# Optimization experiments

Hardware: AMD Instinct MI355X
Metric: run time of the kernel (lower is better)

Reference implementation:

```python
"""Hybrid decoder residual block (Griffin-style gated parallel merge).

Inputs:  x (BATCH, SEQ, D_MODEL) float32, mem (BATCH, MEM_LEN, D_MODEL) float32, plus parameters.
Output:  (BATCH, SEQ, D_MODEL).

Per layer:
  h = RMSNorm(x)
  one combined input projection h @ w_in, columns partitioned into:
    [A: q | k | v] sliding-window GQA (window 128) with per-head sinks and a shared T5 relative bias
    [B: q,k,v (short causal conv + SiLU) | z | beta | alpha] chunked gated DeltaNet
    [M: q] 4-head cross-attention into the memory tokens
    [gate_A | gate_B | gate_M] per-channel sigmoid merge gates (D_MODEL each)
  y = sum_i sigmoid(gate_i) * (branch_i @ w_br_i);  x = x + y @ w_o
  x = x + SwiGLU(RMSNorm(x))
final RMSNorm.
"""
import math
import jax, jax.numpy as jnp
from jax import lax

D_MODEL = 4096
BATCH = 2
SEQ = 8192
DEPTH = 1

MEM_LEN = 256
A_HEADS = 32
A_KV_HEADS = 4
A_HEAD_DIM = 64
WINDOW = 128
BLOCK = 128
N_BUCKETS = 32
MAX_DISTANCE = 128
B_HEADS = 16
B_DK = 128
B_DV = 128
CONV_W = 4
CHUNK = 64
M_HEADS = 4
M_HEAD_DIM = 128
D_FF = -(-8 * D_MODEL // (3 * 256)) * 256

A_Q = A_HEADS * A_HEAD_DIM
A_KV = A_KV_HEADS * A_HEAD_DIM
B_QK = B_HEADS * B_DK
B_V = B_HEADS * B_DV
B_CONV = 2 * B_QK + B_V
M_Q = M_HEADS * M_HEAD_DIM
IN_SIZES = (A_Q, A_KV, A_KV, B_CONV, B_V, B_HEADS, B_HEADS, M_Q, D_MODEL, D_MODEL, D_MODEL)
N_IN = sum(IN_SIZES)
EPS = 1e-6
NEG = -1e30


def rms_norm(x, g):
    xf = x.astype(jnp.float32)
    y = xf * lax.rsqrt(jnp.mean(xf * xf, axis=-1, keepdims=True) + EPS)
    return (y * g.astype(jnp.float32)).astype(x.dtype)


def l2_norm(x):
    return x * lax.rsqrt(jnp.sum(x * x, axis=-1, keepdims=True) + EPS)


def split_cols(t, sizes):
    out = []
    off = 0
    for n in sizes:
        out.append(t[..., off:off + n])
        off += n
    return out


def t5_bucket(n):
    max_exact = N_BUCKETS // 2
    nf = jnp.maximum(n, 1).astype(jnp.float32)
    large = max_exact + (jnp.log(nf / max_exact) / math.log(MAX_DISTANCE / max_exact)
                         * (N_BUCKETS - max_exact)).astype(jnp.int32)
    large = jnp.minimum(large, N_BUCKETS - 1)
    return jnp.where(n < max_exact, n, large)


def swa_sink_attention(q, k, v, sink, rel_bias):
    bsz, s_len = q.shape[0], q.shape[1]
    nb = s_len // BLOCK
    grp = A_HEADS // A_KV_HEADS
    qb = q.reshape(bsz, nb, BLOCK, A_KV_HEADS, grp, A_HEAD_DIM)
    kb = k.reshape(bsz, nb, BLOCK, A_KV_HEADS, A_HEAD_DIM)
    vb = v.reshape(bsz, nb, BLOCK, A_KV_HEADS, A_HEAD_DIM)

    def with_prev(t):
        prev = jnp.pad(t[:, :-1], ((0, 0), (1, 0), (0, 0), (0, 0), (0, 0)))
        return jnp.concatenate([prev, t], axis=2)

    kw, vw = with_prev(kb), with_prev(vb)
    s = jnp.einsum('bnqhgd,bnkhd->bnhgqk', qb, kw).astype(jnp.float32) * (A_HEAD_DIM ** -0.5)
    qi = jnp.arange(BLOCK)[:, None]
    kj = jnp.arange(2 * BLOCK)[None, :]
    dist = qi + BLOCK - kj
    band = (dist >= 0) & (dist < WINDOW)
    exists = (jnp.arange(nb)[:, None, None] > 0) | (kj >= BLOCK)[None]
    mask = band[None] & exists
    bias = rel_bias[t5_bucket(jnp.maximum(dist, 0))].astype(jnp.float32)
    bias = bias.transpose(2, 0, 1).reshape(A_KV_HEADS, grp, BLOCK, 2 * BLOCK)
    s = jnp.where(mask[None, :, None, None], s + bias, NEG)
    sk = sink.astype(jnp.float32).reshape(A_KV_HEADS, grp)[:, :, None, None]
    m = jnp.maximum(jnp.max(s, axis=-1, keepdims=True), sk)
    p = jnp.exp(s - m)
    p = p / (jnp.sum(p, axis=-1, keepdims=True) + jnp.exp(sk - m))
    o = jnp.einsum('bnhgqk,bnkhd->bnqhgd', p.astype(v.dtype), vw)
    return o.reshape(bsz, s_len, A_Q)


def causal_conv(x, w):
    s_len = x.shape[1]
    xp = jnp.pad(x, ((0, 0), (CONV_W - 1, 0), (0, 0)))
    y = xp[:, 0:s_len] * w[0]
    for i in range(1, CONV_W):
        y = y + xp[:, i:i + s_len] * w[i]
    return y


def gated_delta_rule(q, k, v, g, beta):
    bsz, s_len, nh, dk = q.shape
    dv = v.shape[-1]
    n = s_len // CHUNK

    def chunk(t):
        return t.reshape(bsz, n, CHUNK, nh, -1).transpose(0, 3, 1, 2, 4)

    q, k, v = chunk(q), chunk(k), chunk(v)
    g = g.reshape(bsz, n, CHUNK, nh).transpose(0, 3, 1, 2)
    beta = beta.reshape(bsz, n, CHUNK, nh).transpose(0, 3, 1, 2)
    gc = jnp.cumsum(g, axis=-1)
    tri = jnp.tril(jnp.ones((CHUNK, CHUNK), dtype=bool))
    strict = jnp.tril(jnp.ones((CHUNK, CHUNK), dtype=bool), -1)
    decay = jnp.exp(jnp.where(tri, gc[..., :, None] - gc[..., None, :], -jnp.inf))
    kb = k * beta[..., None]
    a_mat = jnp.where(strict, jnp.einsum('bhncd,bhnsd->bhncs', kb, k) * decay, 0.0)
    rhs = jnp.concatenate([v * beta[..., None], kb * jnp.exp(gc)[..., None]], axis=-1)
    sol = lax.linalg.triangular_solve(a_mat + jnp.eye(CHUNK, dtype=a_mat.dtype), rhs,
                                      left_side=True, lower=True)
    u, w = sol[..., :dv], sol[..., dv:]
    att = jnp.where(tri, jnp.einsum('bhncd,bhnsd->bhncs', q, k) * decay, 0.0)

    def step(state, inp):
        q_c, k_c, u_c, w_c, att_c, gc_c = inp
        v_new = u_c - jnp.einsum('bhck,bhkv->bhcv', w_c, state)
        o_c = (jnp.einsum('bhck,bhkv->bhcv', q_c * jnp.exp(gc_c)[..., None], state)
               + jnp.einsum('bhcs,bhsv->bhcv', att_c, v_new))
        g_last = gc_c[..., -1:]
        state = (state * jnp.exp(g_last)[..., None]
                 + jnp.einsum('bhck,bhcv->bhkv', k_c * jnp.exp(g_last - gc_c)[..., None], v_new))
        return state, o_c

    xs = tuple(jnp.moveaxis(t, 2, 0) for t in (q, k, u, w, att, gc))
    state0 = jnp.zeros((bsz, nh, dk, dv), jnp.float32)
    _, o = lax.scan(step, state0, xs)
    return o.transpose(1, 0, 3, 2, 4).reshape(bsz, s_len, nh, dv)


def setup_inputs(seed: int = 0) -> dict:
    key = jax.random.key(seed)
    ks = jax.random.split(key, 24)
    f32 = jnp.float32

    def nrm(k, shape, fan_in):
        return jax.random.normal(k, shape, f32) * (fan_in ** -0.5)

    def gain(k, shape):
        return 1.0 + 0.02 * jax.random.normal(k, shape, f32)

    dt = jnp.exp(jax.random.uniform(ks[5], (DEPTH, B_HEADS), f32, math.log(1e-3), math.log(0.1)))
    return {
        'x': jax.random.normal(ks[0], (BATCH, SEQ, D_MODEL), f32),
        'mem': jax.random.normal(ks[1], (BATCH, MEM_LEN, D_MODEL), f32),
        'rel_bias': 0.1 * jax.random.normal(ks[2], (N_BUCKETS, A_HEADS), f32),
        'g_mix': gain(ks[3], (DEPTH, D_MODEL)),
        'w_in': nrm(ks[4], (DEPTH, D_MODEL, N_IN), D_MODEL),
        'conv_w': nrm(ks[6], (DEPTH, CONV_W, B_CONV), CONV_W),
        'a_log': jnp.log(jax.random.uniform(ks[7], (DEPTH, B_HEADS), f32, 1.0, 16.0)),
        'dt_bias': dt + jnp.log(-jnp.expm1(-dt)),
        'g_dn_out': gain(ks[8], (DEPTH, B_DV)),
        'sinks': 0.5 * jax.random.normal(ks[9], (DEPTH, A_HEADS), f32),
        'g_mem': gain(ks[10], (DEPTH, D_MODEL)),
        'w_mem_kv': nrm(ks[11], (DEPTH, D_MODEL, 2 * M_Q), D_MODEL),
        'w_br_a': nrm(ks[12], (DEPTH, A_Q, D_MODEL), A_Q),
        'w_br_b': nrm(ks[13], (DEPTH, B_V, D_MODEL), B_V),
        'w_br_m': nrm(ks[14], (DEPTH, M_Q, D_MODEL), M_Q),
        'w_o': nrm(ks[15], (DEPTH, D_MODEL, D_MODEL), D_MODEL),
        'g_ffn': gain(ks[16], (DEPTH, D_MODEL)),
        'w_ffn_in': nrm(ks[17], (DEPTH, D_MODEL, 2 * D_FF), D_MODEL),
        'w_ffn_out': nrm(ks[18], (DEPTH, D_FF, D_MODEL), D_FF),
        'g_final': gain(ks[19], (D_MODEL,)),
    }


def reference(x, mem, rel_bias, g_mix, w_in, conv_w, a_log, dt_bias, g_dn_out, sinks, g_mem,
              w_mem_kv, w_br_a, w_br_b, w_br_m, w_o, g_ffn, w_ffn_in, w_ffn_out, g_final):
    f32 = jnp.float32
    bsz, s_len, _ = x.shape
    for l in range(DEPTH):
        h = rms_norm(x, g_mix[l])
        proj = h @ w_in[l]
        a_q, a_k, a_v, b_qkv, b_z, b_b, b_a, m_q, gt_a, gt_b, gt_m = split_cols(proj, IN_SIZES)

        o_a = swa_sink_attention(a_q.reshape(bsz, s_len, A_HEADS, A_HEAD_DIM),
                                 a_k.reshape(bsz, s_len, A_KV_HEADS, A_HEAD_DIM),
                                 a_v.reshape(bsz, s_len, A_KV_HEADS, A_HEAD_DIM),
                                 sinks[l], rel_bias)

        qkv = jax.nn.silu(causal_conv(b_qkv, conv_w[l])).astype(f32)
        bq, bk, bv = split_cols(qkv, (B_QK, B_QK, B_V))
        bq = l2_norm(bq.reshape(bsz, s_len, B_HEADS, B_DK)) * (B_DK ** -0.5)
        bk = l2_norm(bk.reshape(bsz, s_len, B_HEADS, B_DK))
        bv = bv.reshape(bsz, s_len, B_HEADS, B_DV)
        beta = jax.nn.sigmoid(b_b.astype(f32))
        g = -jnp.exp(a_log[l].astype(f32)) * jax.nn.softplus(b_a.astype(f32) + dt_bias[l].astype(f32))
        o_b = gated_delta_rule(bq, bk, bv, g, beta)
        o_b = rms_norm(o_b, g_dn_out[l]) * jax.nn.silu(b_z.reshape(bsz, s_len, B_HEADS, B_DV).astype(f32))
        o_b = o_b.reshape(bsz, s_len, B_V).astype(x.dtype)

        mk, mv = split_cols(rms_norm(mem, g_mem[l]) @ w_mem_kv[l], (M_Q, M_Q))
        mk = mk.reshape(bsz, MEM_LEN, M_HEADS, M_HEAD_DIM)
        mv = mv.reshape(bsz, MEM_LEN, M_HEADS, M_HEAD_DIM)
        sm = jnp.einsum('bshd,bmhd->bhsm', m_q.reshape(bsz, s_len, M_HEADS, M_HEAD_DIM), mk)
        pm = jax.nn.softmax(sm.astype(f32) * (M_HEAD_DIM ** -0.5), axis=-1).astype(x.dtype)
        o_m = jnp.einsum('bhsm,bmhd->bshd', pm, mv).reshape(bsz, s_len, M_Q)

        y = (jax.nn.sigmoid(gt_a) * (o_a @ w_br_a[l])
             + jax.nn.sigmoid(gt_b) * (o_b @ w_br_b[l])
             + jax.nn.sigmoid(gt_m) * (o_m @ w_br_m[l]))
        x = x + y @ w_o[l]

        gate, up = split_cols(rms_norm(x, g_ffn[l]) @ w_ffn_in[l], (D_FF, D_FF))
        x = x + (jax.nn.silu(gate) * up) @ w_ffn_out[l]
    return rms_norm(x, g_final)
```

## Files before the change

kernel.hip:

```cpp
#include <hip/hip_runtime.h>
#include <cstdio>

#ifndef GEMM_MODE
#define GEMM_MODE 1
#endif
#ifndef MK_ONE_LAUNCH
#define MK_ONE_LAUNCH 1
#endif

#define LAS __attribute__((address_space(3)))
#define GAS __attribute__((address_space(1)))
typedef unsigned short bf16_t;
typedef short bf16x8 __attribute__((ext_vector_type(8)));
typedef float f32x4 __attribute__((ext_vector_type(4)));
typedef float f32x2 __attribute__((ext_vector_type(2)));
typedef unsigned u32x4 __attribute__((ext_vector_type(4)));
typedef unsigned u32x2 __attribute__((ext_vector_type(2)));

constexpr int DM = 4096, BATCH = 2, SEQ = 8192, M = BATCH * SEQ, MEMLEN = 256, MEMROWS = BATCH * MEMLEN;
constexpr int N_IN = 23584, NP_IN = 23808;
constexpr int DFF = 11008, KCAT = 4608;
constexpr int A_HEADS = 32, A_KVH = 4, A_HD = 64, WINDOW = 128;
constexpr int B_HEADS = 16, B_DK = 128;
constexpr int M_HEADS = 4, M_HD = 128;
// ... 119 lines not shown
        if (wr == 1) PG8_BAR;
        PG8_WAIT_V(4); PG8_BAR;
        PG8_STAGE(PG8_SB(1, 0), cB + kstep, voffB); PG8_STAGE(PG8_SA(1, 0), cA + kstep, voffA); PG8_STAGE(PG8_SB(1, 1), cB + hstepB + kstep, voffB);
        PG8_WAIT_V(6); PG8_BAR;
    }
    for (;;) {
        const bool has_next = S.next(ui + 1, nxt);
        const char* nA = has_next ? PG8_ATILE(nxt) : cA; const char* nB = has_next ? PG8_BTILE(nxt) : cB;
        for (int t = 0; t < nt; t += 2) {
            const bool last = (t == nt - 2);
            const char* a1 = cA + (size_t)(t + 1) * kstep;
            const char* a2 = last ? nA : cA + (size_t)(t + 2) * kstep; const char* b2 = last ? nB : cB + (size_t)(t + 2) * kstep;
            const char* a3 = a2 + kstep; const char* b3 = b2 + kstep;
            if (last && has_next) S.a_ready(nxt);
            if constexpr (Epi::HOOK) { if (t == Epi::H1 || t == Epi::H2) E.hook(acc, cur, t, wr, wc, fr, fq); }
            if constexpr (SP2 == 2) {
            PG8_LDB(B0, 0, 0); PG8_LDB(B1, 0, 1); PG8_SCHED; PG8_LDA(At, 0, 0);
            PG8_WAIT_V(6); PG8_WAIT_L(0); PG8_BAR; PG8_MMA(0, 0, At, B0); PG8_STAGE(PG8_SA(1, 1), a1 + hstepA, voffA); PG8_MMA(0, 1, At, B1); PG8_BAR; PG8_SCHED;
            PG8_LDA(At, 0, 1);
            PG8_WAIT_V(2); PG8_WAIT_L(0); PG8_BAR; PG8_MMA(1, 0, At, B0); PG8_STAGE(PG8_SB(0, 0), b2, voffB); PG8_STAGE(PG8_SB(0, 1), b2 + hstepB, voffB); PG8_STAGE(PG8_SA(0, 0), a2, voffA); PG8_MMA(1, 1, At, B1); PG8_BAR; PG8_SCHED;
            PG8_LDB(B0, 1, 0); PG8_LDB(B1, 1, 1); PG8_SCHED; PG8_LDA(At, 1, 0);
            PG8_WAIT_V(6); PG8_WAIT_L(0); PG8_BAR; PG8_MMA(0, 0, At, B0); PG8_STAGE(PG8_SA(0, 1), a2 + hstepA, voffA); PG8_MMA(0, 1, At, B1); PG8_BAR; PG8_SCHED;
            PG8_LDA(At, 1, 1);
            PG8_WAIT_V(2); PG8_WAIT_L(0); PG8_BAR; PG8_MMA(1, 0, At, B0); PG8_STAGE(PG8_SB(1, 0), b3, voffB); PG8_STAGE(PG8_SB(1, 1), b3 + hstepB, voffB); PG8_STAGE(PG8_SA(1, 0), a3, voffA); PG8_MMA(1, 1, At, B1); PG8_BAR; PG8_SCHED;
            } else if constexpr (SP2 == 1) {
            PG8_LDB(B0, 0, 0); PG8_LDB(B1, 0, 1); PG8_SCHED; PG8_LDA(At, 0, 0); PG8_STAGE(PG8_SA(1, 1), a1 + hstepA, voffA);
            PG8_WAIT_V(8); PG8_WAIT_L(0); PG8_BAR; PG8_MMA(0, 0, At, B0); PG8_MMA(0, 1, At, B1); PG8_BAR; PG8_SCHED;
            PG8_LDA(At, 0, 1); PG8_STAGE(PG8_SB(0, 0), b2, voffB); PG8_STAGE(PG8_SB(0, 1), b2 + hstepB, voffB); PG8_STAGE(PG8_SA(0, 0), a2, voffA);
            PG8_WAIT_V(8); PG8_WAIT_L(0); PG8_BAR; PG8_MMA(1, 0, At, B0); PG8_MMA(1, 1, At, B1); PG8_BAR; PG8_SCHED;
            PG8_LDB(B0, 1, 0); PG8_LDB(B1, 1, 1); PG8_SCHED; PG8_LDA(At, 1, 0); PG8_STAGE(PG8_SA(0, 1), a2 + hstepA, voffA);
            PG8_WAIT_V(8); PG8_WAIT_L(0); PG8_BAR; PG8_MMA(0, 0, At, B0); PG8_MMA(0, 1, At, B1); PG8_BAR; PG8_SCHED;
            PG8_LDA(At, 1, 1); PG8_STAGE(PG8_SB(1, 0), b3, voffB); PG8_STAGE(PG8_SB(1, 1), b3 + hstepB, voffB); PG8_STAGE(PG8_SA(1, 0), a3, voffA);
            PG8_WAIT_V(8); PG8_WAIT_L(0); PG8_BAR; PG8_MMA(1, 0, At, B0); PG8_MMA(1, 1, At, B1); PG8_BAR; PG8_SCHED;
            } else {
            PG8_LDB(B0, 0, 0); PG8_SCHED; PG8_LDA(At, 0, 0); PG8_STAGE(PG8_SA(1, 1), a1 + hstepA, voffA);
            PG8_WAIT_L(8); PG8_BAR; PG8_WAIT_L(0); PG8_MMA(0, 0, At, B0); PG8_BAR; PG8_SCHED;
            PG8_LDB(B1, 0, 1); PG8_STAGE(PG8_SB(0, 0), b2, voffB);
            PG8_BAR; PG8_WAIT_L(0); PG8_MMA(0, 1, At, B1); PG8_BAR;
            PG8_LDA(At, 0, 1); PG8_STAGE(PG8_SA(0, 0), a2, voffA);
            PG8_BAR; PG8_WAIT_L(0); PG8_MMA(1, 0, At, B0); PG8_BAR; PG8_SCHED;
            PG8_STAGE(PG8_SB(0, 1), b2 + hstepB, voffB);
            PG8_WAIT_V(6); PG8_BAR; PG8_MMA(1, 1, At, B1); PG8_BAR;
            PG8_LDB(B0, 1, 0); PG8_SCHED; PG8_LDA(At, 1, 0); PG8_STAGE(PG8_SA(0, 1), a2 + hstepA, voffA);
            PG8_WAIT_L(8); PG8_BAR; PG8_WAIT_L(0); PG8_MMA(0, 0, At, B0); PG8_BAR; PG8_SCHED;
            PG8_LDB(B1, 1, 1); PG8_STAGE(PG8_SB(1, 0), b3, voffB);
            PG8_BAR; PG8_WAIT_L(0); PG8_MMA(0, 1, At, B1); PG8_BAR;
            PG8_LDA(At, 1, 1); PG8_STAGE(PG8_SA(1, 0), a3, voffA);
            PG8_BAR; PG8_WAIT_L(0); PG8_MMA(1, 0, At, B0); PG8_BAR; PG8_SCHED;
            PG8_STAGE(PG8_SB(1, 1), b3 + hstepB, voffB);
            PG8_WAIT_V(6); PG8_BAR; PG8_MMA(1, 1, At, B1); PG8_BAR;
            }
        }
        if constexpr (ALIGN_EPI) { if (wr == 0) PG8_BAR; }
        E(acc, cur, wr, wc, fr, fq); S.done(cur);
        if (!has_next) break;
#pragma unroll
        for (int a = 0; a < 2; ++a)
#pragma unroll
            for (int b = 0; b < 2; ++b)
#pragma unroll
                for (int m = 0; m < 4; ++m)
#pragma unroll
                    for (int n = 0; n < 2; ++n) acc[a][b][m][n] = (f32x4){0.f, 0.f, 0.f, 0.f};
        cur = nxt; cA = nA; cB = nB; ++ui;
        if constexpr (ALIGN_EPI) { if (wr == 1) PG8_BAR; }
    }
    PG8_WAIT_V(0);
    if constexpr (!ALIGN_EPI) { if (wr == 0) PG8_BAR; }
    PG8_BAR;
#undef PG8_SA
#undef PG8_SB
#undef PG8_STAGE
#undef PG8_LDA
#undef PG8_LDB
#undef PG8_MMA
#undef PG8_WAIT_V
#undef PG8_WAIT_L
#undef PG8_BAR
#undef PG8_SCHED
#undef PG8_ATILE
#undef PG8_BTILE
}

struct EpiInProj {
    static constexpr bool PERM = true, HOOK = false; static constexpr int H1 = -1, H2 = -1;
    bf16_t* acat; bf16_t* kva; bf16_t* bqkv; bf16_t* gates; float* ba; bf16_t* mkv;
    __device__ __forceinline__ void hook(f32x4 (&)[2][2][4][2], const Unit&, int, int, int, int, int) {}
    __device__ __forceinline__ void operator()(const f32x4 (&acc)[2][2][4][2], const Unit& u, int wr, int wc, int fr, int fq) const {
        const int row0 = u.pm * BM + wr * 64 + fr;
        bf16_t* base; int ldc, colt; const int pn = u.pn;
        if (u.sel) { base = mkv; ldc = 1024; colt = pn * 256; }
        else if (pn < 8) { base = acat; ldc = KCAT; colt = pn * 256; }
        else if (pn < 10) { base = kva; ldc = 512; colt = (pn - 8) * 256; }
        else if (pn < 34) { base = bqkv; ldc = 6144; colt = (pn - 10) * 256; }
        else if (pn < 42) { base = acat; ldc = KCAT; colt = 2048 + (pn - 34) * 256; }
        else if (pn < 44) { base = acat; ldc = KCAT; colt = 4096 + (pn - 42) * 256; }
        else if (pn < 92) { base = gates; ldc = 12288; colt = (pn - 44) * 256; }
        else {
            if (wc == 0) {
#pragma unroll
                for (int ai = 0; ai < 2; ++ai)
#pragma unroll
                    for (int m = 0; m < 4; ++m) { float* rowp = ba + (size_t)(row0 + ai * HALF + m * 16) * 32 + 8 * fq;
                        *(f32x4*)(rowp) = acc[ai][0][m][0]; *(f32x4*)(rowp + 4) = acc[ai][0][m][1]; }
            }
            return;
        }
        const int col0 = colt + wc * 32 + 8 * fq; const bool tiled = (base == acat), isgate = (base == gates);
#pragma unroll
        for (int ai = 0; ai < 2; ++ai)
#pragma unroll
            for (int m = 0; m < 4; ++m) { const int r = row0 + ai * HALF + m * 16;
#pragma unroll
                for (int bj = 0; bj < 2; ++bj) { f32x4 v0 = acc[ai][bj][m][0], v1 = acc[ai][bj][m][1];
                    if (isgate) {
#pragma unroll
                        for (int j = 0; j < 4; ++j) { v0[j] = __builtin_amdgcn_rcpf(1.0f + __expf(-v0[j])); v1[j] = __builtin_amdgcn_rcpf(1.0f + __expf(-v1[j])); } }
                    u32x4 w; w.x = cvt_pk_bf16(v0[0], v0[1]); w.y = cvt_pk_bf16(v0[2], v0[3]); w.z = cvt_pk_bf16(v1[0], v1[1]); w.w = cvt_pk_bf16(v1[2], v1[3]);
                    bf16_t* p = tiled ? base + tiled_off(r, col0 + bj * HALF, KCAT / 64) : base + (size_t)r * ldc + col0 + bj * HALF;
                    *(u32x4*)p = w; } }
    }
};

struct EpiMerge {
    static constexpr bool PERM = true, HOOK = true; static constexpr int H1 = 32, H2 = 64;
    const bf16_t* gates; bf16_t* y;
    __device__ __forceinline__ void hook(f32x4 (&acc)[2][2][4][2], const Unit& u, int t, int wr, int wc, int fr, int fq) const {
        const char* gbase = (const char*)gates + ((size_t)(u.pm * BM + wr * 64) * 12288 + (size_t)(u.pn * BM + wc * 32) + (size_t)((t == H1) ? 0 : 4096)) * 2;
        const unsigned loff = (unsigned)(fr * 12288 + 8 * fq) * 2u;
#pragma unroll
        for (int ai = 0; ai < 2; ++ai) {
            u32x4 gp[4][2], gn[4][2];
#pragma unroll
            for (int m = 0; m < 4; ++m)
#pragma unroll
                for (int bj = 0; bj < 2; ++bj) { const char* p = gbase + ((size_t)(ai * HALF + m * 16) * 12288 + bj * HALF) * 2;
                    gp[m][bj] = *(const u32x4*)(p + loff); gn[m][bj] = *(const u32x4*)(p + 8192 + loff); }
            asm volatile("" ::: "memory");
#pragma unroll
            for (int m = 0; m < 4; ++m)
#pragma unroll
                for (int bj = 0; bj < 2; ++bj) {
#pragma unroll
                    for (int q = 0; q < 4; ++q) { const unsigned wp = gp[m][bj][q], wn = gn[m][bj][q];
                        const float r0 = bflo(wp) * __builtin_amdgcn_rcpf(bflo(wn)), r1 = bfhi(wp) * __builtin_amdgcn_rcpf(bfhi(wn));
                        acc[ai][bj][m][q >> 1][(q & 1) * 2] *= r0; acc[ai][bj][m][q >> 1][(q & 1) * 2 + 1] *= r1; } }
            asm volatile("" ::: "memory");
        }
    }
    __device__ __forceinline__ void operator()(const f32x4 (&acc)[2][2][4][2], const Unit& u, int wr, int wc, int fr, int fq) const {
        const int row0 = u.pm * BM + wr * 64 + fr, col0 = u.pn * BM + wc * 32 + 8 * fq;
#pragma unroll
        for (int ai = 0; ai < 2; ++ai) {
            u32x4 gm[4][2];
#pragma unroll
            for (int m = 0; m < 4; ++m)
#pragma unroll
                for (int bj = 0; bj < 2; ++bj) gm[m][bj] = *(const u32x4*)(gates + (size_t)(row0 + ai * HALF + m * 16) * 12288 + 8192 + col0 + bj * HALF);
            asm volatile("" ::: "memory");
#pragma unroll
            for (int m = 0; m < 4; ++m) { const size_t r = (size_t)(row0 + ai * HALF + m * 16);
#pragma unroll
                for (int bj = 0; bj < 2; ++bj) { float o[8];
#pragma unroll
                    for (int q = 0; q < 4; ++q) { o[2 * q] = acc[ai][bj][m][q >> 1][(q & 1) * 2] * bflo(gm[m][bj][q]); o[2 * q + 1] = acc[ai][bj][m][q >> 1][(q & 1) * 2 + 1] * bfhi(gm[m][bj][q]); }
                    u32x4 w; w.x = cvt_pk_bf16(o[0], o[1]); w.y = cvt_pk_bf16(o[2], o[3]); w.z = cvt_pk_bf16(o[4], o[5]); w.w = cvt_pk_bf16(o[6], o[7]);
                    *(u32x4*)(y + tiled_off((int)r, col0 + bj * HALF, DM / 64)) = w; } }
            asm volatile("" ::: "memory");
        }
    }
};

struct EpiWo {
    static constexpr bool PERM = true, HOOK = false; static constexpr int H1 = -1, H2 = -1;
    const float* xin; bf16_t* x1b; bf16_t* h2; const float* gain; float* part;
    __device__ __forceinline__ void hook(f32x4 (&)[2][2][4][2], const Unit&, int, int, int, int, int) {}
    __device__ __forceinline__ void operator()(const f32x4 (&acc)[2][2][4][2], const Unit& u, int wr, int wc, int fr, int fq) const {
        const int row0 = u.pm * BM + wr * 64 + fr, col0 = u.pn * BM + wc * 32 + 8 * fq;
        f32x4 gv[2][2];
#pragma unroll
        for (int bj = 0; bj < 2; ++bj)
#pragma unroll
            for (int n = 0; n < 2; ++n) gv[bj][n] = *(const f32x4*)(gain + col0 + bj * HALF + n * 4);
#pragma unroll
        for (int ai = 0; ai < 2; ++ai) {
#pragma unroll
            for (int mp = 0; mp < 2; ++mp) {
            f32x4 xv[2][2][2];
#pragma unroll
            for (int m2 = 0; m2 < 2; ++m2)
#pragma unroll
                for (int bj = 0; bj < 2; ++bj)
#pragma unroll
                    for (int n = 0; n < 2; ++n) xv[m2][bj][n] = *(const f32x4*)(xin + (size_t)(row0 + ai * HALF + (2 * mp + m2) * 16) * DM + col0 + bj * HALF + n * 4);
            asm volatile("" ::: "memory");
#pragma unroll
            for (int m2 = 0; m2 < 2; ++m2) { const int m = 2 * mp + m2; const int r = row0 + ai * HALF + m * 16; const size_t off = (size_t)r * DM + col0; float s = 0.f;
#pragma unroll
                for (int bj = 0; bj < 2; ++bj) { u32x4 wx, wh;
#pragma unroll
                    for (int n = 0; n < 2; ++n) { const f32x4 x1 = xv[m2][bj][n] + acc[ai][bj][m][n];
                        s += (x1[0] * x1[0] + x1[1] * x1[1]) + (x1[2] * x1[2] + x1[3] * x1[3]);
                        const f32x4 hv = x1 * gv[bj][n];
                        wx[2 * n] = cvt_pk_bf16(x1[0], x1[1]); wx[2 * n + 1] = cvt_pk_bf16(x1[2], x1[3]);
                        wh[2 * n] = cvt_pk_bf16(hv[0], hv[1]); wh[2 * n + 1] = cvt_pk_bf16(hv[2], hv[3]); }
                    *(u32x4*)(x1b + off + bj * HALF) = wx;
                    *(u32x4*)(h2 + tiled_off(r, col0 + bj * HALF, DM / 64)) = wh; }
                s += __shfl_xor(s, 16); s += __shfl_xor(s, 32);
                if (fq == 0) part[(size_t)(u.pn * 4 + wc) * M + r] = s; }
            asm volatile("" ::: "memory");
            }
        }
    }
};

struct EpiFfnIn {
    static constexpr bool PERM = true, HOOK = false; static constexpr int H1 = -1, H2 = -1;
    bf16_t* hid; const LAS float* rs;
    __device__ __forceinline__ void hook(f32x4 (&)[2][2][4][2], const Unit&, int, int, int, int, int) {}
    __device__ __forceinline__ void operator()(const f32x4 (&acc)[2][2][4][2], const Unit& u, int wr, int wc, int fr, int fq) const {
        const int rl0 = wr * 64 + fr, col0 = u.pn * HALF + wc * 32 + 8 * fq;
#pragma unroll
        for (int ai = 0; ai < 2; ++ai)
#pragma unroll
            for (int m = 0; m < 4; ++m) { const int rl = rl0 + ai * HALF + m * 16; const float sc = rs[rl]; float o[8];
#pragma unroll
                for (int n = 0; n < 2; ++n)
#pragma unroll
                    for (int j = 0; j < 4; ++j) { const float gt = acc[ai][0][m][n][j] * sc, up = acc[ai][1][m][n][j] * sc; o[4 * n + j] = siluf_(gt) * up; }
                u32x4 w; w.x = cvt_pk_bf16(o[0], o[1]); w.y = cvt_pk_bf16(o[2], o[3]); w.z = cvt_pk_bf16(o[4], o[5]); w.w = cvt_pk_bf16(o[6], o[7]);
                *(u32x4*)(hid + tiled_off(u.pm * BM + rl, col0, DFF / 64)) = w;
                asm volatile("" ::: "memory"); }
    }
};
struct RsOrder : StaticOrder {
    const float* part; LAS float* rs; int cur_pm;
    __device__ __forceinline__ void a_ready(const Unit& u) {
        if (u.pm == cur_pm) return;
        cur_pm = u.pm;
        const int tid = threadIdx.x, row = tid >> 1, hf = tid & 1; float s = 0.f;
        const float* p = part + (size_t)(hf * 32) * M + (size_t)u.pm * BM + row;
#pragma unroll 8
        for (int j = 0; j < 32; ++j) s += p[(size_t)j * M];
        s += __shfl_xor(s, 1);
        if (hf == 0) rs[row] = 1.0f / sqrtf(s * (1.0f / DM) + EPS);
        asm volatile("s_waitcnt lgkmcnt(0)" ::: "memory");
    }
};

struct EpiFfnOut {
    static constexpr bool PERM = true, HOOK = false; static constexpr int H1 = -1, H2 = -1;
    bf16_t* x1b; float* part;
// ... 570 lines not shown
constexpr int MA_VT = 69632;
__device__ __forceinline__ void mem_unit(int unit, LAS unsigned char* lds, bf16_t* acat, bf16_t* odst, const bf16_t* mkv, int tid, int lane, int wave) {
    const int h = unit & 3, qb = (unit >> 2) & 31, b = unit >> 7;
    const bf16_t* kbase = mkv + (size_t)b * MEMLEN * 1024 + h * 128;
#pragma unroll
    for (int i = 0; i < 8; ++i) { const int idx = tid + 512 * i, row = idx >> 4, ch = idx & 15;
        *(LAS u32x4*)(lds + row * 272 + ch * 16) = *(const u32x4*)(kbase + (size_t)row * 1024 + ch * 8); }
#pragma unroll
    for (int i = 0; i < 8; ++i) { const int idx = tid + 512 * i, key = idx & 255, ch = idx >> 8;
        const u32x4 v = *(const u32x4*)(kbase + (size_t)key * 1024 + 512 + ch * 8);
        const int pos = perm16(key);
#pragma unroll
        for (int e = 0; e < 4; ++e) { *(LAS unsigned short*)(lds + MA_VT + (8 * ch + 2 * e) * 528 + pos * 2) = (unsigned short)(v[e] & 0xffffu);
            *(LAS unsigned short*)(lds + MA_VT + (8 * ch + 2 * e + 1) * 528 + pos * 2) = (unsigned short)(v[e] >> 16); } }
    __syncthreads();
    const int r = lane & 31, hh = lane >> 5;
    bf16_t* qrow = acat + tiled_off(b * SEQ + qb * 256 + 32 * wave + r, 4096 + h * 128, KCAT / 64);
    bf16x8 qf[8];
#pragma unroll
    for (int s = 0; s < 8; ++s) qf[s] = *(const bf16x8*)(qrow + (s >> 2) * 8192 + 16 * (s & 3) + 8 * hh);
    f32x16 o[4];
#pragma unroll
    for (int dt = 0; dt < 4; ++dt)
#pragma unroll
        for (int e = 0; e < 16; ++e) o[dt][e] = 0.f;
    float mx = -1e30f, ls = 0.f;
#pragma unroll 1
    for (int grp = 0; grp < 4; ++grp) {
        f32x16 sc[2]; float gm = -1e30f;
#pragma unroll
        for (int d = 0; d < 2; ++d) { f32x16 acc;
#pragma unroll
            for (int e = 0; e < 16; ++e) acc[e] = 0.f;
#pragma unroll
            for (int s = 0; s < 8; ++s) acc = mfma32(*(const LAS bf16x8*)(lds + (32 * (2 * grp + d) + r) * 272 + (16 * s + 8 * hh) * 2), qf[s], acc);
#pragma unroll
            for (int e = 0; e < 16; ++e) { acc[e] *= 0.08838834764831845f; gm = fmaxf(gm, acc[e]); }
            sc[d] = acc; }
        gm = fmaxf(gm, __shfl_xor(gm, 32));
        const float mn = fmaxf(mx, gm), alpha = __expf(mx - mn);
        float ps = 0.f;
#pragma unroll
        for (int d = 0; d < 2; ++d)
#pragma unroll
            for (int e = 0; e < 16; ++e) { const float p = __expf(sc[d][e] - mn); sc[d][e] = p; ps += p; }
        ps += __shfl_xor(ps, 32);
        ls = ls * alpha + ps; mx = mn;
#pragma unroll
        for (int dt = 0; dt < 4; ++dt)
#pragma unroll
            for (int e = 0; e < 16; ++e) o[dt][e] *= alpha;
#pragma unroll
        for (int d = 0; d < 2; ++d)
#pragma unroll
            for (int s2 = 0; s2 < 2; ++s2) { const bf16x8 pf = pack8(sc[d], 8 * s2);
#pragma unroll
                for (int dt = 0; dt < 4; ++dt) o[dt] = mfma32(*(const LAS bf16x8*)(lds + MA_VT + (32 * dt + r) * 528 + (32 * (2 * grp + d) + 16 * s2) * 2 + hh * 16), pf, o[dt]); }
    }
    const float inv = 1.0f / ls;
#pragma unroll
    for (int dt = 0; dt < 4; ++dt)
#pragma unroll
        for (int g4 = 0; g4 < 4; ++g4) { u32x2 w; w.x = cvt_pk_bf16(o[dt][4 * g4] * inv, o[dt][4 * g4 + 1] * inv); w.y = cvt_pk_bf16(o[dt][4 * g4 + 2] * inv, o[dt][4 * g4 + 3] * inv);
            *(u32x2*)(odst + (qrow - acat) + (dt >> 1) * 8192 + 32 * (dt & 1) + 8 * g4 + 4 * hh) = w; }
    __syncthreads();
}


constexpr int BG_BRA = 128 * 32, BG_BRM = 128 * 8, BG_O = 128 * 64, BG_F1 = (2 * DFF / 32) * 64, BG_F2 = 128 * (DFF / 64);
constexpr int BG_ITEMS = 2 * BG_BRA + BG_BRM + BG_O + BG_F1 + BG_F2;
constexpr int BG_CH = 32;
constexpr int BG_E0 = (2 * BG_BRA + BG_BRM) / BG_CH, BG_E1 = BG_E0 + BG_O / BG_CH, BG_E2 = BG_E1 + BG_F1 / BG_CH, BG_E3 = BG_ITEMS / BG_CH;
static_assert(BG_ITEMS % BG_CH == 0 && (2 * BG_BRA + BG_BRM) % BG_CH == 0 && BG_O % BG_CH == 0 && BG_F1 % BG_CH == 0, "whole chunks per segment");
__device__ __forceinline__ void bg_item(int r, const Args& args, bf16_t* Wbr_t, bf16_t* Wo_t, bf16_t* Wf1_t, bf16_t* Wf2_t, LAS float* scr, int lane) {
    if (r < BG_BRA) { const int kb = r / 128, gd = r % 128; p0_transpose_item(args.w_br_a, DM, gd * 32, kb * 64, Wbr_t, (size_t)gd * 32, KCAT, 0, scr, lane); return; } r -= BG_BRA;
    if (r < BG_BRA) { const int kb = r / 128, gd = r % 128; p0_transpose_item(args.w_br_b, DM, gd * 32, kb * 64, Wbr_t, (size_t)gd * 32, KCAT, 2048, scr, lane); return; } r -= BG_BRA;
    if (r < BG_BRM) { const int kb = r / 128, gd = r % 128; p0_transpose_item(args.w_br_m, DM, gd * 32, kb * 64, Wbr_t, (size_t)gd * 32, KCAT, 4096, scr, lane); return; } r -= BG_BRM;
    if (r < BG_O) { const int kb = r / 128, gd = r % 128; p0_transpose_item(args.w_o, DM, gd * 32, kb * 64, Wo_t, (size_t)gd * 32, DM, 0, scr, lane); return; } r -= BG_O;
    if (r < BG_F1) { const int kb = r / (2 * DFF / 32), gd = r % (2 * DFF / 32), tj = gd / 8, wi = gd % 8;
        const int src = wi < 4 ? tj * 128 + wi * 32 : DFF + tj * 128 + (wi - 4) * 32;
        p0_transpose_item(args.w_ffn_in, 2 * DFF, src, kb * 64, Wf1_t, (size_t)gd * 32, DM, 0, scr, lane); return; } r -= BG_F1;
    { const int kb = r / 128, gd = r % 128; p0_transpose_item(args.w_ffn_out, DM, gd * 32, kb * 64, Wf2_t, (size_t)gd * 32, DFF, 0, scr, lane); }
}

constexpr int CV_DEPTH = 7, CV_NBUF = 9;
static_assert(CV_NBUF * 16384 <= RING_BYTES && CV_NBUF >= CV_DEPTH + 2, "converter ring");
struct CvBlock { const float* src; unsigned ldw; size_t dst; };
__device__ __forceinline__ void cv_issue(const CvBlock& d, LAS unsigned char* buf, int wid, int lane) {
    const unsigned voff = (unsigned)(8 * wid + (lane >> 4)) * (d.ldw * 4u) + (unsigned)(((lane & 15) ^ (2 * wid)) * 16);
#pragma unroll
    for (int j = 0; j < 2; ++j)
        __builtin_amdgcn_global_load_lds((const unsigned*)((const char*)d.src + (size_t)j * 16 * d.ldw + voff), (LAS unsigned*)(buf + (2 * wid + j) * 1024), 16, 0, 0);
}
__device__ __forceinline__ void cv_consume(LAS const unsigned char* buf, unsigned char* dst, int wid, int lane) {
    const int n = 8 * wid + (lane >> 3), kq = lane & 7;
    const LAS float* p = (const LAS float*)(buf + kq * 2048 + (((n >> 2) ^ (2 * kq)) * 16) + (n & 3) * 4);
    float v[8];
#pragma unroll
    for (int i = 0; i < 8; ++i) v[i] = p[i * 64];
    u32x4 o; o.x = cvt_pk_bf16(v[0], v[1]); o.y = cvt_pk_bf16(v[2], v[3]); o.z = cvt_pk_bf16(v[4], v[5]); o.w = cvt_pk_bf16(v[6], v[7]);
    *(u32x4*)(dst + wid * 1024 + lane * 16) = o;
}
template <class Gen>
__device__ __forceinline__ int cv_stream(const Gen& gen, int nb, unsigned char* ws, LAS unsigned char* lds, int wid, int lane, const unsigned* done_flag, unsigned done_need) {
    if (nb <= 0) return 0;
    asm volatile("s_waitcnt vmcnt(0) lgkmcnt(0)" ::: "memory"); __builtin_amdgcn_s_barrier();
    const int pre = nb < CV_DEPTH ? nb : CV_DEPTH;
    for (int p = 0; p < pre; ++p) { const CvBlock d = gen(p); cv_issue(d, lds + (p % CV_NBUF) * 16384, wid, lane); }
    int j = 0, issued = pre;
    while (issued < nb) {
        if ((j & 127) == 127 && done_flag != nullptr) {
            LAS unsigned* slot = (LAS unsigned*)(lds + DEC_OFF + 2048);
            if (wid == 0 && lane == 0) *slot = __hip_atomic_load(done_flag, __ATOMIC_RELAXED, __HIP_MEMORY_SCOPE_AGENT);
            asm volatile("s_waitcnt lgkmcnt(0)" ::: "memory"); __builtin_amdgcn_s_barrier();
            const unsigned v = *(volatile LAS unsigned*)slot;
            if (v >= done_need) break;
        }
        if (j < 6) asm volatile("s_waitcnt vmcnt(12)" ::: "memory"); else asm volatile("s_waitcnt vmcnt(18)" ::: "memory");
        __builtin_amdgcn_s_barrier();
        { const CvBlock d = gen(j); cv_consume(lds + (j % CV_NBUF) * 16384, ws + d.dst, wid, lane); }
        { const CvBlock d = gen(issued); cv_issue(d, lds + (issued % CV_NBUF) * 16384, wid, lane); }
        ++j; ++issued;
    }
    asm volatile("s_waitcnt vmcnt(0)" ::: "memory"); __builtin_amdgcn_s_barrier();
    for (; j < issued; ++j) { const CvBlock d = gen(j); cv_consume(lds + (j % CV_NBUF) * 16384, ws + d.dst, wid, lane); }
    asm volatile("s_waitcnt vmcnt(0) lgkmcnt(0)" ::: "memory"); __builtin_amdgcn_s_barrier();
    return issued;
}
struct CvGenP0 { const float* w_in; const float* w_kv; int w, G;
    __device__ __forceinline__ CvBlock operator()(int p) const { const int b = w + p * G; CvBlock d;
        if (b < 64 * (NP_IN / 64)) { const int kb = b / (NP_IN / 64), ng = b % (NP_IN / 64), n0 = ng * 64; const int col = n0 < 10752 ? n0 : (n0 < 23552 ? n0 + 32 : 10752);
            d.src = w_in + (size_t)kb * 64 * N_IN + col; d.ldw = N_IN; d.dst = WS_WIN + 2 * tiled_off(n0, kb * 64, DM / 64); }
        else { const int r = b - 64 * (NP_IN / 64), kb = r >> 4, ng = r & 15; d.src = w_kv + (size_t)kb * 64 * 1024 + ng * 64; d.ldw = 1024; d.dst = WS_WKV + 2 * tiled_off(ng * 64, kb * 64, DM / 64); }
        return d; } };

__global__ void __launch_bounds__(512, 2) hybrid_fwd(Args args) {
    extern __shared__ __attribute__((aligned(16))) unsigned char lds_raw[];
    LAS unsigned char* lds = (LAS unsigned char*)lds_raw;
    volatile LAS unsigned* MISC = (volatile LAS unsigned*)(lds + MISC_OFF);
    const int tid = threadIdx.x, lane = tid & 63, wave = __builtin_amdgcn_readfirstlane(tid >> 6);
    const int G = gridDim.x, bx = blockIdx.x;
    const int vcu = (G % 8 == 0) ? (bx % 8) * (G / 8) + bx / 8 : bx;
    unsigned char* ws = args.ws;
    unsigned* ctl = (unsigned*)(ws + WS_CTL);
    bf16_t* Win_t = (bf16_t*)(ws + WS_WIN); bf16_t* Wkv_t = (bf16_t*)(ws + WS_WKV); bf16_t* Wbr_t = (bf16_t*)(ws + WS_WBR); bf16_t* Wo_t = (bf16_t*)(ws + WS_WO);
    bf16_t* Wf1_t = (bf16_t*)(ws + WS_WF1); bf16_t* Wf2_t = (bf16_t*)(ws + WS_WF2);
    bf16_t* HB = (bf16_t*)(ws + WS_H); bf16_t* ACAT = (bf16_t*)(ws + WS_ACAT); bf16_t* KVA = (bf16_t*)(ws + WS_KVA); bf16_t* BQKV = (bf16_t*)(ws + WS_BQKV);
    bf16_t* GATES = (bf16_t*)(ws + WS_GATES); float* BA = (float*)(ws + WS_BA); bf16_t* MEMN = (bf16_t*)(ws + WS_MEMN); bf16_t* MKV = (bf16_t*)(ws + WS_MKV);
    float* PART1 = (float*)(ws + WS_PART1); float* PART2 = (float*)(ws + WS_PART2); bf16_t* H2 = (bf16_t*)(ws + WS_H2); bf16_t* HID = (bf16_t*)(ws + WS_HID);
    bf16_t* YB = HB;
    bf16_t* X1B = (bf16_t*)(ws + WS_ACAT);
    bf16_t* GWp = (bf16_t*)(ws + WS_GW); bf16_t* GKDTp = (bf16_t*)(ws + WS_GKDT); bf16_t* GATTp = (bf16_t*)(ws + WS_GATT); float* GLp = (float*)(ws + WS_GL);
    bf16_t* GQGp = (bf16_t*)(ws + WS_GQG); bf16_t* GUTp = (bf16_t*)(ws + WS_GUT); bf16_t* GSTp = (bf16_t*)(ws + WS_GST); bf16_t* GVTp = (bf16_t*)(ws + WS_GVT);

    for (int u = tid; u < (LDS_BYTES - RS_OFF) / 4; u += 512) ((LAS unsigned*)(lds + RS_OFF))[u] = 0u;
    __syncthreads();
    XcdBarrier bar; bar.bar = ctl + CW_BAR; bar.x = 0; bar.st = nullptr;
    if (MK_ONE_LAUNCH) bar = xcd_barrier_post(ctl + CW_BAR, MISC + 8);
    const int lo = args.ph_lo, hi = args.ph_hi;
#ifndef DISABLE_MASK
#define DISABLE_MASK 0
#endif
#define IN(k) (lo <= (k) && (k) < hi && !((DISABLE_MASK >> (k)) & 1))
#ifndef REPEAT_MASK
#define REPEAT_MASK 0
#endif
#define REP(k) for (int _rep = 0; _rep < 1 + ((REPEAT_MASK >> (k)) & 1); ++_rep)
#define ODST_OF(k) ((_rep < ((REPEAT_MASK >> (k)) & 1)) ? (bf16_t*)args.out : ACAT)
#define SEAM(k) do { if (IN(k) && IN((k) + 1)) xcd_barrier(bar); } while (0)
#define AT_LD(p) __hip_atomic_load((p), __ATOMIC_RELAXED, __HIP_MEMORY_SCOPE_AGENT)
#define BG_WORK(need, steal_k) do { \
    LAS int* _qs = (LAS int*)(lds + DEC_OFF + 1024); \
    __syncthreads(); \
    if ((steal_k) >= 0 && tid == 0) (void)__hip_atomic_fetch_add(ctl + CW_DONE + 64 * ((steal_k) < 0 ? 0 : (steal_k)), 1u, __ATOMIC_RELAXED, __HIP_MEMORY_SCOPE_AGENT); \
    for (;;) { \
        if (tid == 0) { const unsigned _hd = AT_LD(ctl + CW_BGHEAD); bool _go = _hd < (unsigned)(need); \
            if (!_go && (steal_k) >= 0 && _hd < (unsigned)BG_E3) _go = AT_LD(ctl + CW_DONE + 64 * ((steal_k) < 0 ? 0 : (steal_k))) < (unsigned)G; \
            _qs[0] = _go ? (int)__hip_atomic_fetch_add(ctl + CW_BGHEAD, 1u, __ATOMIC_RELAXED, __HIP_MEMORY_SCOPE_AGENT) : -1; } \
        __syncthreads(); const int _c = _qs[0]; __syncthreads(); \
        if (_c < 0 || _c >= BG_E3) break; \
        for (int _q = 0; _q < BG_CH / 8; ++_q) bg_item(_c * BG_CH + _q * 8 + wave, args, Wbr_t, Wo_t, Wf1_t, Wf2_t, (LAS float*)(lds + wave * 16384), lane); \
    } } while (0)

    if (IN(0)) REP(0) {
        const int gw = vcu * 8 + wave, NGW = G * 8;
        { constexpr int NBLK = 64 * (NP_IN / 64) + 64 * 16;
          const CvGenP0 gen{args.w_in, args.w_mem_kv, bx, G};
          (void)cv_stream(gen, (NBLK - bx + G - 1) / G, ws, lds, wave, lane, nullptr, 0u); }
        for (int m = gw; m < M; m += NGW) rms_row_to_bf16(args.x + (size_t)m * DM, args.g_mix, HB, m, lane);
        for (int m = gw; m < MEMROWS; m += NGW) rms_row_to_bf16(args.mem + (size_t)m * DM, args.g_mem, MEMN, m, lane);
    }
    SEAM(0);

    if (IN(1)) REP(1) {
        pg8::Gemm g{HB, Win_t, MEMN, Wkv_t, DM};
        pg8::StaticOrder S; S.init(M, NP_IN, G, bx, 8, 4);
        pg8::EpiInProj E{ACAT, KVA, BQKV, GATES, BA, MKV};
        pg8::gemm_phase<pg8::EpiInProj, pg8::StaticOrder, true, GEMM_MODE>(lds, g, S, E);
        BG_WORK(0, -1);
    }
    SEAM(1);

    if (IN(2)) REP(2) {
        const int per = GDN_UNITS / G, u0 = bx * per;
        { const int h = (u0 >> 7) & 15;
          if (tid < 384) { const int idx = tid * 4, xi = idx >> 9, j = (idx >> 7) & 3, c = idx & 127;
              *(LAS f32x4*)((LAS float*)(lds + L_CW) + idx) = *(const f32x4*)(args.conv_w + (size_t)j * 6144 + xi * 2048 + h * 128 + c); } }
        for (int i = 0; i < per; ++i) { int u = u0 + i; asm volatile("" : "+s"(u));
            gdn_local_unit(u, args, lds, BQKV, BA, GWp, GKDTp, GATTp, GLp, GQGp, GUTp, tid, wave); }
        BG_WORK(0, -1);
    }
    SEAM(2);

    if (IN(3)) REP(3) {
        bf16_t* ODST = ODST_OF(3);
        if (bx < 128) {
            const int j = bx >> 3; gdn_scan((bx & 7) * 4 + (j >> 2), j & 3, lds, GWp, GKDTp, GUTp, GLp, GSTp, GVTp, tid, lane, wave);
        }
        {   LAS int* qslot = (LAS int*)(lds + DEC_OFF + 1024);
            for (;;) {
                if (tid == 0) *qslot = (int)__hip_atomic_fetch_add(ctl + CW_QUEUE + 256 * _rep, 1u, __ATOMIC_RELAXED, __HIP_MEMORY_SCOPE_AGENT);
                __syncthreads();
                const int u = *qslot;
                __syncthreads();
                if (u >= 512) break;
                swa_unit(u, args, lds, ACAT, ODST, KVA, tid, lane, wave);
            }
            for (;;) {
                if (tid == 0) *qslot = (int)__hip_atomic_fetch_add(ctl + CW_QUEUE + 64 + 256 * _rep, 1u, __ATOMIC_RELAXED, __HIP_MEMORY_SCOPE_AGENT);
                __syncthreads();
                const int u = *qslot;
                __syncthreads();
                if (u >= 256) break;
                mem_unit(u, lds, ACAT, ODST, MKV, tid, lane, wave);
            }
        }
        BG_WORK(0, 3);
    }
    SEAM(3);

    if (IN(4)) REP(4) {
        bf16_t* ODST = ODST_OF(4);
        { const int per = GDN_UNITS / G; gdn_out_units(bx * per, per, args, lds, ACAT, ODST, GQGp, GATTp, GSTp, GVTp, tid, lane, wave); }
        BG_WORK(BG_E0, -1);
    }
    SEAM(4);

    if (IN(5)) REP(5) {
        pg8::Gemm g{ACAT, Wbr_t, ACAT, Wbr_t, KCAT};
        pg8::StaticOrder S; S.init(M, DM, G, bx);
        pg8::EpiMerge E{GATES, YB};
        pg8::gemm_phase<pg8::EpiMerge, pg8::StaticOrder, true, GEMM_MODE>(lds, g, S, E);
        BG_WORK(BG_E1, -1);
    }
    SEAM(5);

    if (IN(6)) REP(6) {
        pg8::Gemm g{YB, Wo_t, YB, Wo_t, DM};
        pg8::StaticOrder S; S.init(M, DM, G, bx);
        pg8::EpiWo E{args.x, X1B, H2, args.g_ffn, PART1};
        pg8::gemm_phase<pg8::EpiWo, pg8::StaticOrder, true, GEMM_MODE>(lds, g, S, E);
        BG_WORK(BG_E2, -1);
    }
    SEAM(6);

    if (IN(7)) REP(7) {
        pg8::Gemm g{H2, Wf1_t, H2, Wf1_t, DM};
        pg8::RsOrder S; S.init(M, 2 * DFF, G, bx); S.part = PART1; S.rs = (LAS float*)(lds + RS_OFF); S.cur_pm = -1;
        pg8::EpiFfnIn E{HID, (const LAS float*)(lds + RS_OFF)};
        pg8::gemm_phase<pg8::EpiFfnIn, pg8::RsOrder, true, GEMM_MODE>(lds, g, S, E);
        BG_WORK(BG_E3, -1);
// ... 59 lines not shown
```

Measured before the change: 7.887 ms.

## Quantize sigmoid gates to 8-bit fragment layout and revert weight-conversion streaming

Result: no change. 7.816 ms (-0.9%).

```diff
diff --git a/kernel.hip b/kernel.hip
--- a/kernel.hip
+++ b/kernel.hip
@@ -225,6 +225,14 @@
 #undef PG8_BTILE
 }
 
+__device__ __forceinline__ size_t gate_frag_off(int g, int pm, int pn, int s, int tid) { return ((((size_t)(g * 64 + pm) * 16 + pn) * 16 + s) * 512 + tid) * 8; }
+__device__ __forceinline__ unsigned gate_q4(const f32x4 v) {
+    unsigned r = 0;
+#pragma unroll
+    for (int j = 0; j < 4; ++j) { const float s = __builtin_amdgcn_rcpf(1.0f + __expf(-v[j])); const float q = fminf(fmaxf(s * 255.0f + 0.5f, 1.0f), 255.0f); r |= (unsigned)q << (8 * j); }
+    return r;
+}
+__device__ __forceinline__ float gate_b(unsigned w, int k) { return (float)((w >> (8 * k)) & 0xffu); }
 struct EpiInProj {
     static constexpr bool PERM = true, HOOK = false; static constexpr int H1 = -1, H2 = -1;
     bf16_t* acat; bf16_t* kva; bf16_t* bqkv; bf16_t* gates; float* ba; bf16_t* mkv;
@@ -257,8 +265,9 @@
 #pragma unroll
                 for (int bj = 0; bj < 2; ++bj) { f32x4 v0 = acc[ai][bj][m][0], v1 = acc[ai][bj][m][1];
                     if (isgate) {
-#pragma unroll
-                        for (int j = 0; j < 4; ++j) { v0[j] = __builtin_amdgcn_rcpf(1.0f + __expf(-v0[j])); v1[j] = __builtin_amdgcn_rcpf(1.0f + __expf(-v1[j])); } }
+                        u32x2 wq; wq.x = gate_q4(v0); wq.y = gate_q4(v1);
+                        *(u32x2*)((unsigned char*)base + gate_frag_off((pn - 44) >> 4, u.pm, (pn - 44) & 15, (ai * 4 + m) * 2 + bj, (wr * 4 + wc) * 64 + fq * 16 + fr)) = wq;
+                        continue; }
                     u32x4 w; w.x = cvt_pk_bf16(v0[0], v0[1]); w.y = cvt_pk_bf16(v0[2], v0[3]); w.z = cvt_pk_bf16(v1[0], v1[1]); w.w = cvt_pk_bf16(v1[2], v1[3]);
                     bf16_t* p = tiled ? base + tiled_off(r, col0 + bj * HALF, KCAT / 64) : base + (size_t)r * ldc + col0 + bj * HALF;
                     *(u32x4*)p = w; } }
@@ -269,48 +278,33 @@
     static constexpr bool PERM = true, HOOK = true; static constexpr int H1 = 32, H2 = 64;
     const bf16_t* gates; bf16_t* y;
     __device__ __forceinline__ void hook(f32x4 (&acc)[2][2][4][2], const Unit& u, int t, int wr, int wc, int fr, int fq) const {
-        const char* gbase = (const char*)gates + ((size_t)(u.pm * BM + wr * 64) * 12288 + (size_t)(u.pn * BM + wc * 32) + (size_t)((t == H1) ? 0 : 4096)) * 2;
-        const unsigned loff = (unsigned)(fr * 12288 + 8 * fq) * 2u;
-#pragma unroll
-        for (int ai = 0; ai < 2; ++ai) {
-            u32x4 gp[4][2], gn[4][2];
-#pragma unroll
-            for (int m = 0; m < 4; ++m)
-#pragma unroll
-                for (int bj = 0; bj < 2; ++bj) { const char* p = gbase + ((size_t)(ai * HALF + m * 16) * 12288 + bj * HALF) * 2;
-                    gp[m][bj] = *(const u32x4*)(p + loff); gn[m][bj] = *(const u32x4*)(p + 8192 + loff); }
-            asm volatile("" ::: "memory");
-#pragma unroll
-            for (int m = 0; m < 4; ++m)
-#pragma unroll
-                for (int bj = 0; bj < 2; ++bj) {
-#pragma unroll
-                    for (int q = 0; q < 4; ++q) { const unsigned wp = gp[m][bj][q], wn = gn[m][bj][q];
-                        const float r0 = bflo(wp) * __builtin_amdgcn_rcpf(bflo(wn)), r1 = bfhi(wp) * __builtin_amdgcn_rcpf(bfhi(wn));
-                        acc[ai][bj][m][q >> 1][(q & 1) * 2] *= r0; acc[ai][bj][m][q >> 1][(q & 1) * 2 + 1] *= r1; } }
-            asm volatile("" ::: "memory");
-        }
+        const int gsel = (t == H1) ? 0 : 1; const int tid_ = (wr * 4 + wc) * 64 + fq * 16 + fr;
+        const unsigned char* gpb = (const unsigned char*)gates + gate_frag_off(gsel, u.pm, u.pn, 0, tid_); const unsigned char* gnb = (const unsigned char*)gates + gate_frag_off(gsel + 1, u.pm, u.pn, 0, tid_);
+        u32x2 gp[16], gn[16];
+#pragma unroll
+        for (int sl = 0; sl < 16; ++sl) { gp[sl] = *(const u32x2*)(gpb + (size_t)sl * 4096); gn[sl] = *(const u32x2*)(gnb + (size_t)sl * 4096); }
+        asm volatile("" ::: "memory");
+#pragma unroll
+        for (int sl = 0; sl < 16; ++sl) { const int ai = sl >> 3, m = (sl >> 1) & 3, bj = sl & 1;
+#pragma unroll
+            for (int n = 0; n < 2; ++n) { const unsigned wp = n ? gp[sl].y : gp[sl].x, wn = n ? gn[sl].y : gn[sl].x;
+#pragma unroll
+                for (int k = 0; k < 4; ++k) acc[ai][bj][m][n][k] *= gate_b(wp, k) * __builtin_amdgcn_rcpf(gate_b(wn, k)); } }
+        asm volatile("" ::: "memory");
     }
     __device__ __forceinline__ void operator()(const f32x4 (&acc)[2][2][4][2], const Unit& u, int wr, int wc, int fr, int fq) const {
         const int row0 = u.pm * BM + wr * 64 + fr, col0 = u.pn * BM + wc * 32 + 8 * fq;
-#pragma unroll
-        for (int ai = 0; ai < 2; ++ai) {
-            u32x4 gm[4][2];
-#pragma unroll
-            for (int m = 0; m < 4; ++m)
-#pragma unroll
-                for (int bj = 0; bj < 2; ++bj) gm[m][bj] = *(const u32x4*)(gates + (size_t)(row0 + ai * HALF + m * 16) * 12288 + 8192 + col0 + bj * HALF);
-            asm volatile("" ::: "memory");
-#pragma unroll
-            for (int m = 0; m < 4; ++m) { const size_t r = (size_t)(row0 + ai * HALF + m * 16);
-#pragma unroll
-                for (int bj = 0; bj < 2; ++bj) { float o[8];
-#pragma unroll
-                    for (int q = 0; q < 4; ++q) { o[2 * q] = acc[ai][bj][m][q >> 1][(q & 1) * 2] * bflo(gm[m][bj][q]); o[2 * q + 1] = acc[ai][bj][m][q >> 1][(q & 1) * 2 + 1] * bfhi(gm[m][bj][q]); }
-                    u32x4 w; w.x = cvt_pk_bf16(o[0], o[1]); w.y = cvt_pk_bf16(o[2], o[3]); w.z = cvt_pk_bf16(o[4], o[5]); w.w = cvt_pk_bf16(o[6], o[7]);
-                    *(u32x4*)(y + tiled_off((int)r, col0 + bj * HALF, DM / 64)) = w; } }
-            asm volatile("" ::: "memory");
-        }
+        const unsigned char* gmb = (const unsigned char*)gates + gate_frag_off(2, u.pm, u.pn, 0, (wr * 4 + wc) * 64 + fq * 16 + fr);
+        u32x2 gm[16];
+#pragma unroll
+        for (int sl = 0; sl < 16; ++sl) gm[sl] = *(const u32x2*)(gmb + (size_t)sl * 4096);
+        asm volatile("" ::: "memory");
+#pragma unroll
+        for (int sl = 0; sl < 16; ++sl) { const int ai = sl >> 3, m = (sl >> 1) & 3, bj = sl & 1; const size_t r = (size_t)(row0 + ai * HALF + m * 16); float o[8];
+#pragma unroll
+            for (int k = 0; k < 4; ++k) { o[k] = acc[ai][bj][m][0][k] * (gate_b(gm[sl].x, k) * (1.0f / 255.0f)); o[4 + k] = acc[ai][bj][m][1][k] * (gate_b(gm[sl].y, k) * (1.0f / 255.0f)); }
+            u32x4 w; w.x = cvt_pk_bf16(o[0], o[1]); w.y = cvt_pk_bf16(o[2], o[3]); w.z = cvt_pk_bf16(o[4], o[5]); w.w = cvt_pk_bf16(o[6], o[7]);
+            *(u32x4*)(y + tiled_off((int)r, col0 + bj * HALF, DM / 64)) = w; }
     }
 };
 
@@ -1047,57 +1041,6 @@
         p0_transpose_item(args.w_ffn_in, 2 * DFF, src, kb * 64, Wf1_t, (size_t)gd * 32, DM, 0, scr, lane); return; } r -= BG_F1;
     { const int kb = r / 128, gd = r % 128; p0_transpose_item(args.w_ffn_out, DM, gd * 32, kb * 64, Wf2_t, (size_t)gd * 32, DFF, 0, scr, lane); }
 }
-
-constexpr int CV_DEPTH = 7, CV_NBUF = 9;
-static_assert(CV_NBUF * 16384 <= RING_BYTES && CV_NBUF >= CV_DEPTH + 2, "converter ring");
-struct CvBlock { const float* src; unsigned ldw; size_t dst; };
-__device__ __forceinline__ void cv_issue(const CvBlock& d, LAS unsigned char* buf, int wid, int lane) {
-    const unsigned voff = (unsigned)(8 * wid + (lane >> 4)) * (d.ldw * 4u) + (unsigned)(((lane & 15) ^ (2 * wid)) * 16);
-#pragma unroll
-    for (int j = 0; j < 2; ++j)
-        __builtin_amdgcn_global_load_lds((const unsigned*)((const char*)d.src + (size_t)j * 16 * d.ldw + voff), (LAS unsigned*)(buf + (2 * wid + j) * 1024), 16, 0, 0);
-}
-__device__ __forceinline__ void cv_consume(LAS const unsigned char* buf, unsigned char* dst, int wid, int lane) {
-    const int n = 8 * wid + (lane >> 3), kq = lane & 7;
-    const LAS float* p = (const LAS float*)(buf + kq * 2048 + (((n >> 2) ^ (2 * kq)) * 16) + (n & 3) * 4);
-    float v[8];
-#pragma unroll
-    for (int i = 0; i < 8; ++i) v[i] = p[i * 64];
-    u32x4 o; o.x = cvt_pk_bf16(v[0], v[1]); o.y = cvt_pk_bf16(v[2], v[3]); o.z = cvt_pk_bf16(v[4], v[5]); o.w = cvt_pk_bf16(v[6], v[7]);
-    *(u32x4*)(dst + wid * 1024 + lane * 16) = o;
-}
-template <class Gen>
-__device__ __forceinline__ int cv_stream(const Gen& gen, int nb, unsigned char* ws, LAS unsigned char* lds, int wid, int lane, const unsigned* done_flag, unsigned done_need) {
-    if (nb <= 0) return 0;
-    asm volatile("s_waitcnt vmcnt(0) lgkmcnt(0)" ::: "memory"); __builtin_amdgcn_s_barrier();
-    const int pre = nb < CV_DEPTH ? nb : CV_DEPTH;
-    for (int p = 0; p < pre; ++p) { const CvBlock d = gen(p); cv_issue(d, lds + (p % CV_NBUF) * 16384, wid, lane); }
-    int j = 0, issued = pre;
-    while (issued < nb) {
-        if ((j & 127) == 127 && done_flag != nullptr) {
-            LAS unsigned* slot = (LAS unsigned*)(lds + DEC_OFF + 2048);
-            if (wid == 0 && lane == 0) *slot = __hip_atomic_load(done_flag, __ATOMIC_RELAXED, __HIP_MEMORY_SCOPE_AGENT);
-            asm volatile("s_waitcnt lgkmcnt(0)" ::: "memory"); __builtin_amdgcn_s_barrier();
-            const unsigned v = *(volatile LAS unsigned*)slot;
-            if (v >= done_need) break;
-        }
-        if (j < 6) asm volatile("s_waitcnt vmcnt(12)" ::: "memory"); else asm volatile("s_waitcnt vmcnt(18)" ::: "memory");
-        __builtin_amdgcn_s_barrier();
-        { const CvBlock d = gen(j); cv_consume(lds + (j % CV_NBUF) * 16384, ws + d.dst, wid, lane); }
-        { const CvBlock d = gen(issued); cv_issue(d, lds + (issued % CV_NBUF) * 16384, wid, lane); }
-        ++j; ++issued;
-    }
-    asm volatile("s_waitcnt vmcnt(0)" ::: "memory"); __builtin_amdgcn_s_barrier();
-    for (; j < issued; ++j) { const CvBlock d = gen(j); cv_consume(lds + (j % CV_NBUF) * 16384, ws + d.dst, wid, lane); }
-    asm volatile("s_waitcnt vmcnt(0) lgkmcnt(0)" ::: "memory"); __builtin_amdgcn_s_barrier();
-    return issued;
-}
-struct CvGenP0 { const float* w_in; const float* w_kv; int w, G;
-    __device__ __forceinline__ CvBlock operator()(int p) const { const int b = w + p * G; CvBlock d;
-        if (b < 64 * (NP_IN / 64)) { const int kb = b / (NP_IN / 64), ng = b % (NP_IN / 64), n0 = ng * 64; const int col = n0 < 10752 ? n0 : (n0 < 23552 ? n0 + 32 : 10752);
-            d.src = w_in + (size_t)kb * 64 * N_IN + col; d.ldw = N_IN; d.dst = WS_WIN + 2 * tiled_off(n0, kb * 64, DM / 64); }
-        else { const int r = b - 64 * (NP_IN / 64), kb = r >> 4, ng = r & 15; d.src = w_kv + (size_t)kb * 64 * 1024 + ng * 64; d.ldw = 1024; d.dst = WS_WKV + 2 * tiled_off(ng * 64, kb * 64, DM / 64); }
-        return d; } };
 
 __global__ void __launch_bounds__(512, 2) hybrid_fwd(Args args) {
     extern __shared__ __attribute__((aligned(16))) unsigned char lds_raw[];
@@ -1148,10 +1091,17 @@
     } } while (0)
 
     if (IN(0)) REP(0) {
+        LAS float* scr = (LAS float*)(lds + wave * 16384);
         const int gw = vcu * 8 + wave, NGW = G * 8;
-        { constexpr int NBLK = 64 * (NP_IN / 64) + 64 * 16;
-          const CvGenP0 gen{args.w_in, args.w_mem_kv, bx, G};
-          (void)cv_stream(gen, (NBLK - bx + G - 1) / G, ws, lds, wave, lane, nullptr, 0u); }
+        constexpr int I_IN = (NP_IN / 32) * 64, I_KV = 32 * 64;
+        constexpr int NITEMS = I_IN + I_KV;
+        for (int it = gw; it < NITEMS; it += NGW) {
+            int r = it;
+            if (r < I_IN) { const int kb = r / (NP_IN / 32), gd = r % (NP_IN / 32), n0 = gd * 32;
+                const int src = n0 < 10752 ? n0 : (n0 < 23552 ? n0 + 32 : (n0 < 23584 ? n0 - 23552 + 10752 : -1));
+                p0_transpose_item(args.w_in, N_IN, src, kb * 64, Win_t, (size_t)n0, DM, 0, scr, lane); continue; } r -= I_IN;
+            { const int kb = r / 32, gd = r % 32; p0_transpose_item(args.w_mem_kv, 1024, gd * 32, kb * 64, Wkv_t, (size_t)gd * 32, DM, 0, scr, lane); }
+        }
         for (int m = gw; m < M; m += NGW) rms_row_to_bf16(args.x + (size_t)m * DM, args.g_mix, HB, m, lane);
         for (int m = gw; m < MEMROWS; m += NGW) rms_row_to_bf16(args.mem + (size_t)m * DM, args.g_mem, MEMN, m, lane);
     }
```
